# Kernel tuning notes

Hardware: AMD Instinct MI355X
Metric: run time of the kernel (lower is better)

Reference implementation:

```python
import jax
import jax.numpy as jnp
from jax import lax
import numpy as np

D_MODEL = 2048
BATCH = 8
SEQ = 2048
DEPTH = 2

GRID_W = 64
CTX_LEN = 256
EPS = 1e-6

NA_HEAD_DIM = 128
NA_HEADS = D_MODEL // 256
NA_WIDTH = NA_HEADS * NA_HEAD_DIM
NA_WIN_ROWS = 8
NA_WIN_COLS = 16
NA_QCOL_BLOCK = 16
NA_KCOL_BLOCK = NA_QCOL_BLOCK + NA_WIN_COLS

HG_HEADS = D_MODEL // 512
HG_KEY_DIM = 128
HG_VAL_DIM = 128
HG_KEY_WIDTH = HG_HEADS * HG_KEY_DIM
HG_WIDTH = HG_HEADS * HG_VAL_DIM
HG_CHUNK = 64

GM_GROUPS = D_MODEL // 512
GM_GROUP_DIM = 128
GM_WIDTH = GM_GROUPS * GM_GROUP_DIM
GM_CHUNK = 128

MIX_WIDTH = NA_WIDTH + HG_WIDTH + GM_WIDTH
IN_SPLITS = [NA_WIDTH] * 3 + [HG_KEY_WIDTH] * 3 + [HG_WIDTH] * 2 + [GM_WIDTH] * 2
IN_WIDTH = sum(IN_SPLITS)
MLP_HIDDEN = 4 * D_MODEL


def _rmsnorm(x, w):
    xf = x.astype(jnp.float32)
    y = xf * lax.rsqrt(jnp.mean(xf * xf, axis=-1, keepdims=True) + EPS)
    return (y * w.astype(jnp.float32)).astype(x.dtype)


def _ada(cond, w, b):
    m = jnp.einsum('...d,de->...e', jax.nn.silu(cond), w) + b
    return jnp.split(m[..., None, :], 6, axis=-1)


def _modulate(h, shift, scale):
    return h * (1 + scale) + shift


def _split_heads(t, h):
    bsz, n, _ = t.shape
    return t.reshape(bsz, n, h, -1).transpose(0, 2, 1, 3)


def _merge_heads(t):
    bsz, h, n, d = t.shape
    return t.transpose(0, 2, 1, 3).reshape(bsz, n, h * d)


def _dense_attention(q, k, v):
    s = jnp.einsum('bhqd,bhkd->bhqk', q, k).astype(jnp.float32) * (q.shape[-1] ** -0.5)
    p = jax.nn.softmax(s, axis=-1).astype(v.dtype)
    return jnp.einsum('bhqk,bhkd->bhqd', p, v)


def _na_latent(q, k, v, k_ctx, v_ctx, rpb):
    bsz, h, t, dh = q.shape
    rows = t // GRID_W
    kr = min(NA_WIN_ROWS, rows)
    n_cb = GRID_W // NA_QCOL_BLOCK
    scale = dh ** -0.5
    qcol = np.arange(GRID_W).reshape(n_cb, NA_QCOL_BLOCK)
    kstart = np.clip(np.arange(n_cb) * NA_QCOL_BLOCK - NA_WIN_COLS // 2, 0, GRID_W - NA_KCOL_BLOCK)
    kcol = kstart[:, None] + np.arange(NA_KCOL_BLOCK)[None, :]
    wstart = np.clip(qcol - NA_WIN_COLS // 2, 0, GRID_W - NA_WIN_COLS)
    col_valid = (kcol[:, None, :] >= wstart[:, :, None]) & (kcol[:, None, :] < wstart[:, :, None] + NA_WIN_COLS)
    dcol = np.clip(kcol[:, None, :] - qcol[:, :, None], 1 - NA_WIN_COLS, NA_WIN_COLS - 1) + NA_WIN_COLS - 1
    col_bias = rpb.astype(jnp.float32)[:, :, dcol]
    qg = q.reshape(bsz, h, rows, n_cb, NA_QCOL_BLOCK, dh)
    kg = k.reshape(bsz, h, rows, GRID_W, dh)
    vg = v.reshape(bsz, h, rows, GRID_W, dh)
    n_lat = kr * NA_KCOL_BLOCK

    def row_block(r):
        r0 = jnp.clip(r - kr // 2, 0, rows - kr)
        q_r = lax.dynamic_index_in_dim(qg, r, axis=2, keepdims=False)
        k_r = lax.dynamic_slice_in_dim(kg, r0, kr, axis=2)[:, :, :, kcol]
        v_r = lax.dynamic_slice_in_dim(vg, r0, kr, axis=2)[:, :, :, kcol]
        s_lat = jnp.einsum('bhjqd,bhrjkd->bhjqrk', q_r, k_r).astype(jnp.float32) * scale
        drow = r0 + jnp.arange(kr) - r + (NA_WIN_ROWS - 1)
        bias = jnp.take(col_bias, drow, axis=1).transpose(0, 2, 3, 1, 4)
        s_lat = jnp.where(col_valid[:, :, None, :], s_lat + bias, -jnp.inf)
        s_ctx = jnp.einsum('bhjqd,bhcd->bhjqc', q_r, k_ctx).astype(jnp.float32) * scale
        s_all = jnp.concatenate([s_lat.reshape(bsz, h, n_cb, NA_QCOL_BLOCK, n_lat), s_ctx], axis=-1)
        p = jax.nn.softmax(s_all, axis=-1).astype(v.dtype)
        p_lat = p[..., :n_lat].reshape(bsz, h, n_cb, NA_QCOL_BLOCK, kr, NA_KCOL_BLOCK)
        o = (jnp.einsum('bhjqrk,bhrjkd->bhjqd', p_lat, v_r)
             + jnp.einsum('bhjqc,bhcd->bhjqd', p[..., n_lat:], v_ctx))
        return o.reshape(bsz, h, GRID_W, dh)

    o = lax.map(row_block, jnp.arange(rows))
    return o.transpose(1, 2, 0, 3, 4).reshape(bsz, h, t, dh)


def _forget_gate(f_logits, lb):
    lb = lb.reshape(HG_HEADS, 1, HG_KEY_DIM).astype(jnp.float32)
    log_f = jnp.logaddexp(jnp.log(lb), jnp.log1p(-lb) + jax.nn.log_sigmoid(f_logits))
    return log_f, -jnp.expm1(log_f)


def _gla_chunk_scan(q, k, v, log_f, s0):
    bsz, h, t, dk = q.shape
    dv = v.shape[-1]
    n = t // HG_CHUNK

    def chunks(a):
        return a.reshape(bsz, h, n, HG_CHUNK, a.shape[-1]).transpose(2, 0, 1, 3, 4)

    incl = np.tril(np.ones((HG_CHUNK, HG_CHUNK), dtype=bool))[:, :, None]

    def step(s, xs):
        qc, kc, vc, gc = xs
        b = jnp.cumsum(gc, axis=2)
        diff = b[:, :, :, None, :] - b[:, :, None, :, :]
        decay = jnp.exp(jnp.where(incl, diff, -jnp.inf))
        att = jnp.einsum('bhtd,bhsd,bhtsd->bhts', qc, kc, decay)
        o = (jnp.einsum('bhts,bhsv->bhtv', att, vc)
             + jnp.einsum('bhtd,bhdv->bhtv', qc * jnp.exp(b), s))
        b_end = b[:, :, -1:, :]
        s_new = (jnp.exp(b_end[:, :, 0, :, None]) * s
                 + jnp.einsum('bhsd,bhsv->bhdv', kc * jnp.exp(b_end - b), vc))
        return s_new, o

    s_fin, o = lax.scan(step, s0, (chunks(q), chunks(k), chunks(v), chunks(log_f)))
    return o.transpose(1, 2, 0, 3, 4).reshape(bsz, h, t, dv), s_fin


def _gate_norm(o, g, w):
    o = o * lax.rsqrt(jnp.mean(o * o, axis=-1, keepdims=True) + EPS) * w.astype(jnp.float32)
    return (_merge_heads(o) * jax.nn.silu(g.astype(jnp.float32))).astype(g.dtype)


def _hgrn2(parts_c, parts_l, lb_fw, lb_bw, norm_w, need_ctx):
    scale = HG_KEY_DIM ** -0.5

    def prep(parts):
        q, f_fw, f_bw, i, g = parts
        hk = lambda t: _split_heads(t, HG_HEADS).astype(jnp.float32)
        return jax.nn.silu(hk(q)) * scale, hk(f_fw), hk(f_bw), hk(i), g

    qc, fwc, bwc, ic, gc = prep(parts_c)
    ql, fwl, bwl, il, gl = prep(parts_l)
    flip = lambda a: jnp.flip(a, axis=2)
    outs_c, outs_l = [], []
    for fc, fl, lb, rev in ((fwc, fwl, lb_fw, False), (bwc, bwl, lb_bw, True)):
        logf_c, k_c = _forget_gate(fc, lb)
        logf_l, k_l = _forget_gate(fl, lb)
        seq_c = (qc, k_c, ic, logf_c)
        seq_l = (ql, k_l, il, logf_l)
        if rev:
            seq_c = tuple(flip(a) for a in seq_c)
            seq_l = tuple(flip(a) for a in seq_l)
        s0 = jnp.zeros((qc.shape[0], HG_HEADS, HG_KEY_DIM, HG_VAL_DIM), jnp.float32)
        o_c, s_ctx = _gla_chunk_scan(seq_c[0], seq_c[1], seq_c[2], seq_c[3], s0)
        o_l, _ = _gla_chunk_scan(seq_l[0], seq_l[1], seq_l[2], seq_l[3], s_ctx)
        if rev:
            o_c, o_l = flip(o_c), flip(o_l)
        outs_c.append(o_c)
        outs_l.append(o_l)
    out_l = _gate_norm(outs_l[0] + outs_l[1], gl, norm_w)
    out_c = _gate_norm(outs_c[0] + outs_c[1], gc, norm_w) if need_ctx else None
    return out_c, out_l


def _chunk_gmlp(u, v, ln_w, ws, bs):
    bsz, t, _ = u.shape
    n = t // GM_CHUNK
    uf = jax.nn.gelu(u.astype(jnp.float32))
    vf = jax.nn.gelu(v.astype(jnp.float32)).reshape(bsz, n, GM_CHUNK, GM_GROUPS, GM_GROUP_DIM)
    mu = jnp.mean(vf, axis=-1, keepdims=True)
    var = jnp.mean(jnp.square(vf - mu), axis=-1, keepdims=True)
    vn = (vf - mu) * lax.rsqrt(var + EPS) * ln_w.astype(jnp.float32).reshape(GM_GROUPS, GM_GROUP_DIM)
    mixed = jnp.einsum('gpq,bnqgd->bnpgd', ws.astype(jnp.float32), vn) + bs.astype(jnp.float32).T[:, :, None]
    return (uf * mixed.reshape(bsz, t, GM_WIDTH)).astype(u.dtype)


def _token_mixers(hc, hl, w_in, w_out, rpb, lb_fw, lb_bw, hg_norm_w, gm_ln_w, gm_ws, gm_bs, need_ctx):
    dt = hl.dtype
    idx = np.cumsum(IN_SPLITS)[:-1].tolist()
    pc = jnp.split(jnp.einsum('btd,de->bte', hc, w_in), idx, axis=-1)
    pl = jnp.split(jnp.einsum('btd,de->bte', hl, w_in), idx, axis=-1)
    ka_c, va_c = _split_heads(pc[1], NA_HEADS), _split_heads(pc[2], NA_HEADS)
    oa_l = _na_latent(_split_heads(pl[0], NA_HEADS), _split_heads(pl[1], NA_HEADS),
                      _split_heads(pl[2], NA_HEADS), ka_c, va_c, rpb)
    ob_c, ob_l = _hgrn2(pc[3:8], pl[3:8], lb_fw, lb_bw, hg_norm_w, need_ctx)
    oc_l = _chunk_gmlp(pl[8], pl[9], gm_ln_w, gm_ws, gm_bs)
    y_l = jnp.einsum('bte,ed->btd', jnp.concatenate([_merge_heads(oa_l).astype(dt), ob_l.astype(dt), oc_l.astype(dt)], axis=-1), w_out)
    if not need_ctx:
        return None, y_l
    oa_c = _dense_attention(_split_heads(pc[0], NA_HEADS), ka_c, va_c)
    oc_c = _chunk_gmlp(pc[8], pc[9], gm_ln_w, gm_ws, gm_bs)
    y_c = jnp.einsum('bte,ed->btd', jnp.concatenate([_merge_heads(oa_c).astype(dt), ob_c.astype(dt), oc_c.astype(dt)], axis=-1), w_out)
    return y_c, y_l


def _sq_relu_mlp(h, w1, w2):
    a = jax.nn.relu(jnp.einsum('btd,df->btf', h, w1))
    return jnp.einsum('btf,fd->btd', a * a, w2)


def setup_inputs(seed: int = 0) -> dict:
    key = jax.random.key(seed)
    ks = jax.random.split(key, 19)
    nrm = jax.random.normal
    f32 = jnp.float32
    d = D_MODEL
    return {
        "x": nrm(ks[0], (BATCH, SEQ, d), f32),
        "c": nrm(ks[1], (BATCH, d), f32),
        "ctx": nrm(ks[2], (BATCH, CTX_LEN, d), f32),
        "c_ctx": nrm(ks[3], (d,), f32),
        "ada_w": nrm(ks[4], (DEPTH, d, 6 * d), f32) * (0.5 * d ** -0.5),
        "ada_b": 0.02 * nrm(ks[5], (DEPTH, 6 * d), f32),
        "norm1_w": 1.0 + 0.02 * nrm(ks[6], (DEPTH, d), f32),
        "norm2_w": 1.0 + 0.02 * nrm(ks[7], (DEPTH, d), f32),
        "w_in": nrm(ks[8], (DEPTH, d, IN_WIDTH), f32) * d ** -0.5,
        "na_rpb": 0.1 * nrm(ks[9], (DEPTH, NA_HEADS, 2 * NA_WIN_ROWS - 1, 2 * NA_WIN_COLS - 1), f32),
        "hg_lb_logits": 0.5 * nrm(ks[10], (DEPTH, 2, HG_KEY_WIDTH), f32),
        "hg_norm_w": 1.0 + 0.02 * nrm(ks[11], (DEPTH, HG_VAL_DIM), f32),
        "gm_ln_w": 1.0 + 0.02 * nrm(ks[12], (DEPTH, GM_WIDTH), f32),
        "gm_ws": nrm(ks[13], (DEPTH, GM_GROUPS, GM_CHUNK, GM_CHUNK), f32) * GM_CHUNK ** -0.5,
        "gm_bs": 1.0 + 0.02 * nrm(ks[14], (DEPTH, GM_GROUPS, GM_CHUNK), f32),
        "w_out": nrm(ks[15], (DEPTH, MIX_WIDTH, d), f32) * MIX_WIDTH ** -0.5,
        "mlp_w1": nrm(ks[16], (DEPTH, d, MLP_HIDDEN), f32) * d ** -0.5,
        "mlp_w2": nrm(ks[17], (DEPTH, MLP_HIDDEN, d), f32) * MLP_HIDDEN ** -0.5,
        "final_norm_w": 1.0 + 0.02 * nrm(ks[18], (d,), f32),
    }
# ... rest of the reference not shown
```

## Files before the change

### kernel.hip

```cpp
#include <hip/hip_runtime.h>
#include <hip/hip_cooperative_groups.h>
#include <cstdio>
namespace cg = cooperative_groups;

#ifndef ONE_LAUNCH
#define ONE_LAUNCH 1
#endif

#define LAS __attribute__((address_space(3)))
typedef unsigned short bf16_t;
typedef short bf16x8 __attribute__((ext_vector_type(8)));
typedef short s16x4 __attribute__((ext_vector_type(4)));
typedef float f32x4 __attribute__((ext_vector_type(4)));
typedef unsigned u32x4 __attribute__((ext_vector_type(4)));
typedef unsigned u32x2 __attribute__((ext_vector_type(2)));

constexpr int DM = 2048, NB = 8, TL = 2048, CT = 256, ML = NB * TL, MC = NB * CT, MT = ML + MC;
constexpr int NIN = 6656, HID = 8192;
constexpr size_t WT_IN = 0, WT_OUT = (size_t)NIN * DM, WT_1 = WT_OUT + (size_t)DM * DM, WT_2 = WT_1 + (size_t)HID * DM, WT_LAYER = WT_2 + (size_t)DM * HID;
constexpr int LDS_BYTES = 131072 + 64;
constexpr int NPL = 8;
constexpr int NPHASE = 2 + 2 * NPL;
constexpr int C_NAQ = 0, C_NAK = 1024, C_NAV = 2048, C_HQ = 3072, C_HF = 3584, C_HI = 4608, C_HG = 5120, C_GU = 5632, C_GV = 6144;

struct Params {
    const float *x, *c, *ctx, *c_ctx, *ada_w, *ada_b, *n1w, *n2w, *w_in, *rpb, *lb_logits, *hg_nw, *gm_lnw, *gm_ws, *gm_bs, *w_out, *w1, *w2, *fnw;
    float* out;
    float* xc;
    bf16_t* wt;
    bf16_t* h;
    bf16_t* mix;
    bf16_t* big;
    float* mod;
    unsigned* bar;
    bf16_t* ug;
    bf16_t* qfg;
    float* aeg;
    bf16_t* oib;
};
typedef const Params __attribute__((address_space(4)))* KParams;

__device__ __forceinline__ unsigned cvt_pk_bf16(float lo, float hi) { unsigned r; asm("v_cvt_pk_bf16_f32 %0, %1, %2" : "=v"(r) : "v"(lo), "v"(hi)); return r; }
__device__ __forceinline__ float bf2f(bf16_t b) { return __uint_as_float(((unsigned)b) << 16); }
__device__ __forceinline__ float bflo(unsigned w) { return __uint_as_float(w << 16); }
__device__ __forceinline__ float bfhi(unsigned w) { return __uint_as_float(w & 0xffff0000u); }
__device__ __forceinline__ bf16_t f2bf(float f) { return (bf16_t)(cvt_pk_bf16(f, 0.f) & 0xffffu); }
__device__ __forceinline__ void mfma_settle(f32x4& a) { asm volatile("s_nop 7\n\ts_nop 7\n\ts_nop 3" : "+v"(a)); }
__device__ __forceinline__ float rowmax4(float x) {
    auto r = __builtin_amdgcn_permlane16_swap(__float_as_uint(x), __float_as_uint(x), false, false); x = fmaxf(__uint_as_float(r[0]), __uint_as_float(r[1]));
    auto s = __builtin_amdgcn_permlane32_swap(__float_as_uint(x), __float_as_uint(x), false, false); return fmaxf(__uint_as_float(s[0]), __uint_as_float(s[1]));
}
__device__ __forceinline__ float rowsum4(float x) {
    auto r = __builtin_amdgcn_permlane16_swap(__float_as_uint(x), __float_as_uint(x), false, false); x = __uint_as_float(r[0]) + __uint_as_float(r[1]);
    auto s = __builtin_amdgcn_permlane32_swap(__float_as_uint(x), __float_as_uint(x), false, false); return __uint_as_float(s[0]) + __uint_as_float(s[1]);
}
__device__ __forceinline__ void lds_barrier() { asm volatile("s_waitcnt lgkmcnt(0)" ::: "memory"); __builtin_amdgcn_s_barrier(); asm volatile("" ::: "memory"); }
__device__ __forceinline__ int tid_o() { int t = (int)threadIdx.x; asm volatile("" : "+v"(t)); return t; }
__device__ __forceinline__ int bid_o() { int t = (int)blockIdx.x; asm volatile("" : "+s"(t)); return t; }
__device__ __forceinline__ int next_item(unsigned* ctr, volatile LAS unsigned* slot) {
    __syncthreads();
    if (threadIdx.x == 0) *slot = atomicAdd(ctr, 1u);
    __syncthreads();
    return (int)*slot;
}
__device__ __forceinline__ float gelu_tanh(float x) { const float z = 0.7978845608028654f * (x + 0.044715f * x * x * x); return x * __builtin_amdgcn_rcpf(1.0f + __expf(-2.0f * z)); }
__device__ __forceinline__ float silu_f(float x) { return x * __builtin_amdgcn_rcpf(1.0f + __expf(-x)); }

namespace pg8 {
constexpr int BM = 256, BK = 64, HALF = 128, HTB = HALF * BK * 2, STAGE_BYTES = 8 * HTB, NXCD = 8, WGM = 8;
__device__ __forceinline__ int lds_byte(int r, int c) { const int st = (r >> 4) * 2 + (c >> 5), rr = r & 15, cc = c & 31, ob = rr * 64 + cc * 2; return st * 1024 + (ob ^ (((ob >> 9) & 1) << 5)); }
__device__ __forceinline__ void stage_rc(int b, int& R, int& C) { const int st = b / 1024, sb = b % 1024, swz = sb ^ (((sb >> 9) & 1) << 5); R = (st >> 1) * 16 + swz / 64; C = (st & 1) * 32 + (swz % 64) / 2; }
__device__ __forceinline__ int perm32(int rho) { const int n = rho >> 4, i = rho & 15; return 8 * (i >> 2) + 4 * n + (i & 3); }
struct Unit { int pm, pn, ks; };
struct Gemm { const bf16_t* A; const bf16_t* Bt; int M, N, K; int ld; };
struct StaticOrder {
    int nM, nN, nwg, G, c;
    __device__ void init(int M, int N, int G_, int c_) { nM = M / BM; nN = N / BM; nwg = nM * nN; G = G_; c = c_; }
    __device__ bool next(int i, Unit& u) const {
        const long L = (long)i * G + c; if (L >= nwg) return false;
        int wgid = (int)L; { const int q = nwg / NXCD, r = nwg % NXCD, xcd = wgid % NXCD, off = wgid / NXCD; wgid = (xcd < r ? xcd * (q + 1) : r * (q + 1) + (xcd - r) * q) + off; }
        const int nig = WGM * nN, gid = wgid / nig, fm = gid * WGM, gsz = (nM - fm) < WGM ? (nM - fm) : WGM;
        u.pm = fm + ((wgid % nig) % gsz); u.pn = (wgid % nig) / gsz; u.ks = 0; return true;
    }
};

struct InOrder {
    StaticOrder lat; int G, c, ncc, trim;
    __device__ void init(int G_, int c_, int trim_) { lat.init(16384, 6656, G_, c_); G = G_; c = c_; trim = trim_; ncc = trim_ ? 14 : 26; }
    __device__ bool next(int i, Unit& u) const {
        const int L = i * G + c;
        if (L < 1664) return lat.next(i, u);
        const int e = L - 1664; if (e >= 8 * ncc) return false;
        const int cr = e / ncc, ci = e - cr * ncc;
        u.pm = 64 + cr; u.pn = trim ? (ci < 8 ? 4 + ci : 6 + ci) : ci; u.ks = 0; return true;
    }
};
struct SplitOrder {
    int nM, nN, nS, G, c;
    __device__ void init(int M, int N, int nS_, int G_, int c_) { nM = M / BM; nN = N / BM; nS = nS_; G = G_; c = c_; }
    __device__ bool next(int i, Unit& u) const {
        const int L = i * G + c; if (L >= nM * nN * nS) return false;
        u.ks = L / (nM * nN); const int r = L - u.ks * (nM * nN); u.pn = r / nM; u.pm = r - u.pn * nM; return true;
    }
};
template <int ACT  > struct EpiBf16 {
    static constexpr bool PERM = true;
    bf16_t* O; int ldc;
    __device__ __forceinline__ void operator()(const f32x4 (&acc)[2][2][4][2], const Unit& u, int wr, int wc, int fr, int fq) const {
        const int row0 = u.pm * BM + wr * 64 + fr, col0 = u.pn * BM + wc * 32 + 8 * fq;
// ... 187 lines not shown
        const int l = item / 96, cb = item % 96, tx = tid & 31, ty = tid >> 5;
        const float* W = p->ada_w + (size_t)l * 2048 * 12288 + cb * 128 + tx * 4;
        f32x4 acc[9];
#pragma unroll
        for (int r = 0; r < 9; ++r) acc[r] = (f32x4){0.f, 0.f, 0.f, 0.f};
#pragma unroll 8
        for (int dd = 0; dd < 128; ++dd) { const int d = ty * 128 + dd; const f32x4 w = *(const f32x4*)(W + (size_t)d * 12288);
#pragma unroll
            for (int r = 0; r < 9; ++r) acc[r] += sc[r * 2048 + d] * w; }
#pragma unroll
        for (int r = 0; r < 9; ++r)
#pragma unroll
            for (int j = 0; j < 4; ++j) acc[r][j] += __shfl_xor(acc[r][j], 32);
        if ((tid & 32) == 0) { const int wave = tid >> 6;
#pragma unroll
            for (int r = 0; r < 9; ++r) *(LAS f32x4*)&red[(wave * 9 + r) * 128 + tx * 4] = acc[r]; }
        __syncthreads();
        for (int o = tid; o < 9 * 128; o += 512) { const int r = o >> 7, cc = o & 127; float s = 0.f;
#pragma unroll
            for (int w = 0; w < 8; ++w) s += red[(w * 9 + r) * 128 + cc];
            p->mod[((size_t)l * 9 + r) * 12288 + cb * 128 + cc] = s + p->ada_b[l * 12288 + cb * 128 + cc]; }
        __syncthreads();
    }
}

struct TTile { const float* W; bf16_t* Wt; int K, N, tk, tn; };
__device__ __forceinline__ TTile tile_desc(KParams p, int it) {
    TTile t; const int l = it / 3136; int r = it % 3136; size_t off;
    if (r < 832) { t.W = p->w_in + (size_t)l * DM * NIN; t.K = DM; t.N = NIN; off = WT_IN; }
    else if (r < 1088) { r -= 832; t.W = p->w_out + (size_t)l * DM * DM; t.K = DM; t.N = DM; off = WT_OUT; }
    else if (r < 2112) { r -= 1088; t.W = p->w1 + (size_t)l * DM * HID; t.K = DM; t.N = HID; off = WT_1; }
    else { r -= 2112; t.W = p->w2 + (size_t)l * HID * DM; t.K = HID; t.N = DM; off = WT_2; }
    const int ntn = t.N / 128; t.tk = r / ntn; t.tn = r % ntn; t.Wt = p->wt + (size_t)l * WT_LAYER + off; return t;
}
__device__ __forceinline__ void tile_load(f32x4 (&v)[8], const TTile& t, int tid) {
    const int kr = tid >> 5, n4 = tid & 31;
#pragma unroll
    for (int i = 0; i < 8; ++i) v[i] = *(const f32x4*)(t.W + (size_t)(t.tk * 128 + kr + 16 * i) * t.N + t.tn * 128 + n4 * 4);
}
template <class F>
__device__ __forceinline__ void transpose_tiles(KParams p, LAS unsigned char* lds, int n_it, const F& tile_of) {
    const int tid = tid_o();
    LAS float* tile = (LAS float*)lds;
    if (n_it <= 0) return;
    f32x4 v[8];
    TTile cur = tile_desc(p, tile_of(0));
    tile_load(v, cur, tid);
    for (int it = 0; it < n_it; ++it) {
        { const int kr = tid >> 5, n4 = tid & 31;
#pragma unroll
          for (int i = 0; i < 8; ++i) { LAS float* t = tile + (kr + 16 * i) * 129 + n4 * 4; t[0] = v[i][0]; t[1] = v[i][1]; t[2] = v[i][2]; t[3] = v[i][3]; } }
        TTile nxt = cur;
        if (it + 1 < n_it) { nxt = tile_desc(p, tile_of(it + 1)); tile_load(v, nxt, tid); }
        lds_barrier();
        { const int nr = tid >> 4, k8 = tid & 15;
#pragma unroll
          for (int i = 0; i < 4; ++i) { const int n = nr + 32 * i; float f[8];
#pragma unroll
              for (int j = 0; j < 8; ++j) f[j] = tile[(k8 * 8 + j) * 129 + n];
              u32x4 w; w.x = cvt_pk_bf16(f[0], f[1]); w.y = cvt_pk_bf16(f[2], f[3]); w.z = cvt_pk_bf16(f[4], f[5]); w.w = cvt_pk_bf16(f[6], f[7]);
              *(u32x4*)(cur.Wt + (size_t)(cur.tn * 128 + n) * cur.K + cur.tk * 128 + k8 * 8) = w; } }
        lds_barrier();
        cur = nxt;
    }
}
__device__ void prepass(KParams p, LAS unsigned char* lds) {
    const int tid = tid_o(), bid = bid_o();
    if (bid < 192) { ada_prep(p, lds); ada_item(p, bid, lds); }
    const int n_it = bid < 192 ? 14 : 24;
    auto tile_of = [&](int k) { return k < 14 ? k * 256 + bid : 3584 + (k - 14) * 64 + (bid - 192); };
    int it = 0; const int it_end = n_it;
    transpose_tiles(p, lds, it_end, tile_of);
}

__device__ __forceinline__ const float* norm_src(KParams p, int l, bool from_input, int row) {
    return row < ML ? ((from_input ? p->x : p->out) + (size_t)row * DM) : (((from_input || l == 0) ? p->ctx : p->xc) + (size_t)(row - ML) * DM);
}
__device__ __forceinline__ void norm_phase(KParams p, int l, int which  , int M) {
    const int tid = tid_o(), wave = tid >> 6, lane = tid & 63;
    const float* nw = (which ? p->n2w : p->n1w) + l * DM;
    const bool from_input = (l == 0 && which == 0);
    const int g = bid_o() * 8 + wave, row0 = (g >> 8) * 2048 + (g & 255);
    const bool has_ctx = M > ML;
    f32x4 v[8], vn[8], wsc[8], sh[8];
    auto load_mod = [&](int r) { const float* md = p->mod + ((size_t)l * 9 + r) * 12288 + which * 6144;
#pragma unroll
        for (int i = 0; i < 8; ++i) { const int col = 4 * (lane + 64 * i); sh[i] = *(const f32x4*)(md + col); wsc[i] = *(const f32x4*)(nw + col) * (1.0f + *(const f32x4*)(md + 2048 + col)); } };
    auto finish = [&](int row) {
        float ss = 0.f;
#pragma unroll
        for (int i = 0; i < 8; ++i) ss += v[i][0] * v[i][0] + v[i][1] * v[i][1] + v[i][2] * v[i][2] + v[i][3] * v[i][3];
#pragma unroll
        for (int o = 32; o >= 1; o >>= 1) ss += __shfl_xor(ss, o);
        const float rstd = rsqrtf(ss * (1.0f / DM) + 1e-6f);
        bf16_t* dst = p->h + (size_t)row * DM;
#pragma unroll
        for (int i = 0; i < 8; ++i) { const int col = 4 * (lane + 64 * i);
            const f32x4 y = v[i] * rstd * wsc[i] + sh[i];
            u32x2 o; o.x = cvt_pk_bf16(y[0], y[1]); o.y = cvt_pk_bf16(y[2], y[3]); *(u32x2*)(dst + col) = o; } };
#pragma unroll
    for (int i = 0; i < 8; ++i) v[i] = *(const f32x4*)(norm_src(p, l, from_input, row0) + 4 * (lane + 64 * i));
    load_mod(g >> 8);
    for (int k = 0; k < 8; ++k) {
        const int row = row0 + 256 * k;
        if (k + 1 < 8 || has_ctx) { const int nrow = k + 1 < 8 ? row + 256 : ML + g;
#pragma unroll
            for (int i = 0; i < 8; ++i) vn[i] = *(const f32x4*)(norm_src(p, l, from_input, nrow) + 4 * (lane + 64 * i)); }
        finish(row);
#pragma unroll
        for (int i = 0; i < 8; ++i) v[i] = vn[i];
    }
    if (has_ctx) {
        const int row = ML + g;
        load_mod(8);
        const bool fold_mlp = (l == 1 && which == 0), fold_mix = (l == 0 && which == 1);
// ... 52 lines not shown
    LAS bf16_t* QI = (LAS bf16_t*)lds;
    LAS bf16_t* KI = QI + 64 * QS;
    LAS bf16_t* KE = KI + 160 * QS;
    LAS bf16_t* VT = KE + 128 * KES;
    LAS float* F8 = (LAS float*)(VT + 128 * KES);
    LAS bf16_t* QFl = (LAS bf16_t*)(F8 + 1024);
    const int seq = item / 36, n = item - seq * 36;
    const int dir = seq & 1, hh = (seq >> 1) & 3, b = seq >> 3;
    const int dp = lane, tb = wid, I = tb >> 1;
    const int Iw = wid >> 1, vh = wid & 1;
    float lb[2] = {0.f, 0.f};
    if (l == 1) {
#pragma unroll
        for (int e = 0; e < 2; ++e) { const float l0 = p->lb_logits[dir * 512 + hh * 128 + 2 * dp + e], l1 = p->lb_logits[1024 + dir * 512 + hh * 128 + 2 * dp + e]; lb[e] = __builtin_amdgcn_rcpf(1.0f + __expf(l0 - l1)); } }
    const bf16_t* P = p->big;
    bf16_t* ohg = p->h + (size_t)dir * MT * 512;
    const int base = hg_chunk_base(b, dir, n);
    const bool skip_out = (l == 1 && n < 4);
    bf16_t* qfg = p->qfg + (size_t)item * 64 * 128;
    bf16_t* ug = p->ug + (size_t)item * 128 * 128;
    float pr[2][8], qv[2][8], kv[2][8];
    {
        unsigned xw[8], qw[8];
#pragma unroll
        for (int i = 0; i < 8; ++i) { const int tau = 8 * tb + i; const bf16_t* rowp = P + (size_t)(base + (dir ? 63 - tau : tau)) * NIN + hh * 128 + 2 * dp;
            xw[i] = *(const unsigned*)(rowp + C_HF + dir * 512); qw[i] = *(const unsigned*)(rowp + C_HQ); }
#pragma unroll
        for (int e = 0; e < 2; ++e) {
            const float omlb = 1.0f - lb[e];
            float run = 1.0f;
#pragma unroll
            for (int i = 0; i < 8; ++i) {
                const float x = e ? bfhi(xw[i]) : bflo(xw[i]), q = e ? bfhi(qw[i]) : bflo(qw[i]);
                const float ex = __expf(-fabsf(x));
                const float r = __builtin_amdgcn_rcpf(1.0f + ex);
                const float sp = x >= 0.f ? r : ex * r, sn = x >= 0.f ? ex * r : r;
                run *= lb[e] + omlb * sp;
                pr[e][i] = run;
                kv[e][i] = omlb * sn;
                qv[e][i] = q * __builtin_amdgcn_rcpf(1.0f + __expf(-q)) * 0.08838834764831845f;
            }
        }
        typedef float f32x2v __attribute__((ext_vector_type(2)));
        *(LAS f32x2v*)(F8 + tb * 128 + 2 * dp) = (f32x2v){pr[0][7], pr[1][7]};
    }
    { const int tau = tid >> 3, vc = tid & 7; const size_t row = (size_t)(base + (dir ? 63 - tau : tau));
      const bf16_t* srcv = P + row * NIN + C_HI + hh * 128 + 16 * vc;
      const u32x4 w0 = *(const u32x4*)srcv, w1 = *(const u32x4*)(srcv + 8);
      LAS bf16_t* dst = VT + (16 * vc) * KES + (tau ^ (8 * vc));
      dst[0 * KES] = (bf16_t)(w0.x & 0xffffu); dst[1 * KES] = (bf16_t)(w0.x >> 16); dst[2 * KES] = (bf16_t)(w0.y & 0xffffu); dst[3 * KES] = (bf16_t)(w0.y >> 16);
      dst[4 * KES] = (bf16_t)(w0.z & 0xffffu); dst[5 * KES] = (bf16_t)(w0.z >> 16); dst[6 * KES] = (bf16_t)(w0.w & 0xffffu); dst[7 * KES] = (bf16_t)(w0.w >> 16);
      dst[8 * KES] = (bf16_t)(w1.x & 0xffffu); dst[9 * KES] = (bf16_t)(w1.x >> 16); dst[10 * KES] = (bf16_t)(w1.y & 0xffffu); dst[11 * KES] = (bf16_t)(w1.y >> 16);
      dst[12 * KES] = (bf16_t)(w1.z & 0xffffu); dst[13 * KES] = (bf16_t)(w1.z >> 16); dst[14 * KES] = (bf16_t)(w1.w & 0xffffu); dst[15 * KES] = (bf16_t)(w1.w >> 16); }
    lds_barrier();
    {
        typedef float f32x2v __attribute__((ext_vector_type(2)));
        f32x2v F[8];
#pragma unroll
        for (int j = 0; j < 8; ++j) F[j] = *(const LAS f32x2v*)(F8 + j * 128 + 2 * dp);
        const f32x2v one = (f32x2v){1.0f, 1.0f};
        f32x2v eRI = one, eEnd = one, eK[4], hf = one;
#pragma unroll
        for (int j = 0; j < 8; ++j) { if (j < 2 * I) eRI *= F[j]; else eEnd *= F[j]; if (j == tb - 1 && (tb & 1)) hf = F[j]; }
        { f32x2v run = one;
#pragma unroll
          for (int Ip = 0; Ip < 4; ++Ip) { if (Ip > I) run *= F[2 * Ip - 2 < 0 ? 0 : 2 * Ip - 2] * F[2 * Ip - 1 < 0 ? 0 : 2 * Ip - 1]; eK[Ip] = run; } }
        unsigned kew[2][4];
#pragma unroll
        for (int i = 0; i < 8; ++i) {
            const int tau = 8 * tb + i;
            float qi[2], ke[2];
#pragma unroll
            for (int e = 0; e < 2; ++e) { const float ep = pr[e][i] * hf[e]; const float en = __builtin_amdgcn_rcpf(fmaxf(ep, 1.8e-35f)); qi[e] = qv[e][i] * ep; ke[e] = kv[e][i] * en; }
            *(LAS unsigned*)(QI + tau * QS + 2 * dp) = cvt_pk_bf16(qi[0], qi[1]);
            *(LAS unsigned*)(QFl + tau * QS + 2 * dp) = cvt_pk_bf16(qi[0] * eRI[0], qi[1] * eRI[1]);
#pragma unroll
            for (int Ip = 0; Ip < 4; ++Ip) if (Ip >= I) *(LAS unsigned*)(KI + (16 * ((Ip * (Ip + 1)) >> 1) + tau) * QS + 2 * dp) = cvt_pk_bf16(ke[0] * eK[Ip][0], ke[1] * eK[Ip][1]);
            const float k0 = ke[0] * eEnd[0], k1 = ke[1] * eEnd[1];
            if (i & 1) { kew[0][i >> 1] = cvt_pk_bf16(kv[0][i - 1], k0); kew[1][i >> 1] = cvt_pk_bf16(kv[1][i - 1], k1); } else { kv[0][i] = k0; kv[1][i] = k1; }
        }
#pragma unroll
        for (int e = 0; e < 2; ++e) { u32x4 w; w.x = kew[e][0]; w.y = kew[e][1]; w.z = kew[e][2]; w.w = kew[e][3]; *(LAS u32x4*)(KE + (2 * dp + e) * KES + 8 * tb) = w; }
        if (tb == 0) { typedef float f32x2g __attribute__((ext_vector_type(2))); *(f32x2g*)(p->aeg + (size_t)item * 128 + 2 * dp) = (f32x2g){eEnd[0], eEnd[1]}; }
    }
    lds_barrier();
#pragma unroll
    for (int k = 0; k < 4; ++k) { const int g = tid + 512 * k, ln = g & 63, half = (g >> 6) & 1, ks = (g >> 7) & 3, mt = g >> 9;
        const u32x2 w = *(const LAS u32x2*)(QFl + (16 * mt + (ln & 15)) * QS + 32 * ks + 16 * half + 4 * (ln >> 4));
        *(u32x2*)(qfg + (size_t)g * 4) = w; }
    if (!skip_out) {
        const int koff = 16 * ((Iw * (Iw + 1)) >> 1);
        bf16x8 qb[4];
#pragma unroll
        for (int ks = 0; ks < 4; ++ks) qb[ks] = *(const LAS bf16x8*)(QI + (16 * Iw + fr) * QS + 32 * ks + 8 * fq);
        f32x4 at[4];
#pragma unroll
        for (int J = 0; J < 4; ++J) {
            at[J] = (f32x4){0.f, 0.f, 0.f, 0.f};
            if (J <= Iw) {
#pragma unroll
                for (int ks = 0; ks < 4; ++ks) { const bf16x8 a = *(const LAS bf16x8*)(KI + (koff + 16 * J + fr) * QS + 32 * ks + 8 * fq); at[J] = __builtin_amdgcn_mfma_f32_16x16x32_bf16(a, qb[ks], at[J], 0, 0, 0); }
                mfma_settle(at[J]);
                if (J == Iw) {
#pragma unroll
                    for (int r = 0; r < 4; ++r) if (4 * fq + r > fr) at[J][r] = 0.f; }
            }
        }
        u32x4 aw[2];
#pragma unroll
        for (int kp = 0; kp < 2; ++kp) { aw[kp].x = cvt_pk_bf16(at[2 * kp][0], at[2 * kp][1]); aw[kp].y = cvt_pk_bf16(at[2 * kp][2], at[2 * kp][3]); aw[kp].z = cvt_pk_bf16(at[2 * kp + 1][0], at[2 * kp + 1][1]); aw[kp].w = cvt_pk_bf16(at[2 * kp + 1][2], at[2 * kp + 1][3]); }
#pragma unroll
        for (int nt = 0; nt < 4; ++nt) {
            const int vrow = vh * 64 + nt * 16 + fr;
            f32x4 oacc = (f32x4){0.f, 0.f, 0.f, 0.f};
#pragma unroll
            for (int kp = 0; kp < 2; ++kp) {
                const int sw = 8 * (vh * 4 + nt);
                const u32x2 b0 = *(const LAS u32x2*)(VT + vrow * KES + ((32 * kp + 4 * fq) ^ sw)), b1 = *(const LAS u32x2*)(VT + vrow * KES + ((32 * kp + 16 + 4 * fq) ^ sw));
                u32x4 bw; bw.x = b0.x; bw.y = b0.y; bw.z = b1.x; bw.w = b1.y;
                oacc = __builtin_amdgcn_mfma_f32_16x16x32_bf16(__builtin_bit_cast(bf16x8, aw[kp]), __builtin_bit_cast(bf16x8, bw), oacc, 0, 0, 0);
            }
            mfma_settle(oacc);
#pragma unroll
            for (int r = 0; r < 4; ++r) { const int tau = 16 * Iw + 4 * fq + r; const size_t row = (size_t)(base + (dir ? 63 - tau : tau));
                ohg[row * 512 + hh * 128 + vrow] = f2bf(oacc[r]); }
        }
    }
    {
        bf16x8 ka[2];
#pragma unroll
        for (int ks = 0; ks < 2; ++ks) ka[ks] = *(const LAS bf16x8*)(KE + (16 * wid + fr) * KES + 32 * ks + 8 * fq);
#pragma unroll
        for (int nt = 0; nt < 8; ++nt) {
            f32x4 u = (f32x4){0.f, 0.f, 0.f, 0.f};
#pragma unroll
            for (int ks = 0; ks < 2; ++ks) { const bf16x8 bv = *(const LAS bf16x8*)(VT + (16 * nt + fr) * KES + ((32 * ks + 8 * fq) ^ (8 * nt))); u = __builtin_amdgcn_mfma_f32_16x16x32_bf16(ka[ks], bv, u, 0, 0, 0); }
            mfma_settle(u);
            u32x2 o; o.x = cvt_pk_bf16(u[0], u[1]); o.y = cvt_pk_bf16(u[2], u[3]);
            *(u32x2*)(ug + ((nt * 8 + wid) * 64 + lane) * 4) = o;
        }
    }
    lds_barrier();
}

struct HgUA { u32x2 u[8]; f32x4 ae[8]; };
__device__ __forceinline__ void hgB_load_u(HgUA& s, KParams p, int c, int wid, int lane, int fq) {
    const bf16_t* ug = p->ug + (size_t)c * 128 * 128 + (wid * 8 * 64 + lane) * 4;
    const float* ae = p->aeg + (size_t)c * 128 + 4 * fq;
#pragma unroll
    for (int m = 0; m < 8; ++m) { s.u[m] = *(const u32x2*)(ug + m * 256); s.ae[m] = *(const f32x4*)(ae + 16 * m); }
}
__device__ void hgB_seq(KParams p, int l, int seq, LAS unsigned char* lds) {
    const int tid = tid_o(), wid = tid >> 6, lane = tid & 63, fr = lane & 15, fq = lane >> 4;
    const int dir = seq & 1, hh = (seq >> 1) & 3, b = seq >> 3;
    const int vs = wid >> 1, vt = wid & 1;
    bf16_t* oib = p->oib + (size_t)((dir * 4 + hh) * 4 + vs) * MT * 32 + vt * 16 + fr;
    f32x4 S[8];
#pragma unroll
    for (int m = 0; m < 8; ++m) S[m] = (f32x4){0.f, 0.f, 0.f, 0.f};
    const bf16_t* qsrc = p->qfg + (size_t)seq * 36 * 64 * 128 + tid * 16;
    u32x4 qr0[2], qr1[2];
    { const u32x4 a0 = *(const u32x4*)qsrc, a1 = *(const u32x4*)(qsrc + 8);
      *(LAS u32x4*)(lds + tid * 32) = a0; *(LAS u32x4*)(lds + tid * 32 + 16) = a1; }
    qr0[0] = *(const u32x4*)(qsrc + 8192); qr0[1] = *(const u32x4*)(qsrc + 8192 + 8);
    qr1[0] = *(const u32x4*)(qsrc + 2 * 8192); qr1[1] = *(const u32x4*)(qsrc + 2 * 8192 + 8);
    HgUA sA, sB;
    hgB_load_u(sA, p, seq * 36, wid, lane, fq); hgB_load_u(sB, p, seq * 36 + 1, wid, lane, fq);
    auto step = [&](HgUA& s, int n) {
        if (n + 1 < 36) { LAS unsigned char* d = lds + ((n + 1) % 3) * 16384 + tid * 32; *(LAS u32x4*)d = qr0[0]; *(LAS u32x4*)(d + 16) = qr0[1]; }
        qr0[0] = qr1[0]; qr0[1] = qr1[1];
        if (n + 3 < 36) { qr1[0] = *(const u32x4*)(qsrc + (size_t)(n + 3) * 8192); qr1[1] = *(const u32x4*)(qsrc + (size_t)(n + 3) * 8192 + 8); }
        lds_barrier();
        const bool skip_out = (l == 1 && n < 4);
        if (!skip_out) {
            const int base = hg_chunk_base(b, dir, n);
            const LAS unsigned char* qf = lds + (n % 3) * 16384 + lane * 8;
            u32x4 bw[4];
#pragma unroll
            for (int ks = 0; ks < 4; ++ks) { bw[ks].x = cvt_pk_bf16(S[2 * ks][0], S[2 * ks][1]); bw[ks].y = cvt_pk_bf16(S[2 * ks][2], S[2 * ks][3]); bw[ks].z = cvt_pk_bf16(S[2 * ks + 1][0], S[2 * ks + 1][1]); bw[ks].w = cvt_pk_bf16(S[2 * ks + 1][2], S[2 * ks + 1][3]); }
            f32x4 oacc[4];
#pragma unroll
            for (int mt = 0; mt < 4; ++mt) {
                oacc[mt] = (f32x4){0.f, 0.f, 0.f, 0.f};
#pragma unroll
                for (int ks = 0; ks < 4; ++ks) {
                    const u32x2 qa = *(const LAS u32x2*)(qf + ((mt * 4 + ks) * 2 + 0) * 512), qc = *(const LAS u32x2*)(qf + ((mt * 4 + ks) * 2 + 1) * 512);
                    u32x4 aw; aw.x = qa.x; aw.y = qa.y; aw.z = qc.x; aw.w = qc.y;
                    oacc[mt] = __builtin_amdgcn_mfma_f32_16x16x32_bf16(__builtin_bit_cast(bf16x8, aw), __builtin_bit_cast(bf16x8, bw[ks]), oacc[mt], 0, 0, 0);
                }
            }
            asm volatile("s_nop 7\n\ts_nop 7\n\ts_nop 3" : "+v"(oacc[0]), "+v"(oacc[1]), "+v"(oacc[2]), "+v"(oacc[3]));
#pragma unroll
            for (int mt = 0; mt < 4; ++mt)
#pragma unroll
                for (int r = 0; r < 4; ++r) { const int tau = 16 * mt + 4 * fq + r; oib[(size_t)(base + (dir ? 63 - tau : tau)) * 32] = f2bf(oacc[mt][r]); }
        }
#pragma unroll
        for (int m = 0; m < 8; ++m) {
            S[m][0] = S[m][0] * s.ae[m][0] + bflo(s.u[m].x); S[m][1] = S[m][1] * s.ae[m][1] + bfhi(s.u[m].x);
            S[m][2] = S[m][2] * s.ae[m][2] + bflo(s.u[m].y); S[m][3] = S[m][3] * s.ae[m][3] + bfhi(s.u[m].y);
        }
        if (n + 2 < 36) hgB_load_u(s, p, seq * 36 + n + 2, wid, lane, fq);
    };
    for (int n = 0; n < 36; n += 2) { step(sA, n); step(sB, n + 1); }
    asm volatile("s_waitcnt vmcnt(0)" ::: "memory");
    __syncthreads();
    if (threadIdx.x == 0) { __builtin_amdgcn_fence(__ATOMIC_RELEASE, "agent"); asm volatile("s_waitcnt vmcnt(0)" ::: "memory"); __hip_atomic_fetch_add(p->bar + 3456 + 64 * 3 + 16 * l, 1u, __ATOMIC_RELAXED, __HIP_MEMORY_SCOPE_AGENT); }
}

constexpr int VS = 72;
constexpr int NA_KT = 64 * QS * 2, NA_VT = 128 * VS * 2, NA_BUF = NA_KT + NA_VT;
__device__ void na_item(KParams p, int l, int item, LAS unsigned char* lds) {
    const int tid = tid_o(), wid = tid >> 6, lane = tid & 63, fr = lane & 15, fq = lane >> 4;
    LAS float* RPB = (LAS float*)(lds + 2 * NA_BUF);
    const bf16_t* P = p->big;
    const float LOG2E = 1.4426950408889634f;
    const bool is_lat = item < 512;
    int b, hh, g4 = 0;
    if (is_lat) { g4 = item & 7; hh = (item >> 3) & 7; b = item >> 6; } else { const int it = item - 512; hh = it & 7; b = it >> 3; }
    const int j = wid & 3;
    int rq[2] = {0, 0}, r0w[2] = {0, 0}, qtok0[2];
#pragma unroll
    for (int t = 0; t < 2; ++t) {
        if (is_lat) { rq[t] = 4 * g4 + (wid >> 2) + 2 * t; r0w[t] = min(max(rq[t] - 4, 0), 24); qtok0[t] = b * TL + rq[t] * 64 + 16 * j; }
        else qtok0[t] = ML + b * CT + t * 128 + 16 * wid;
    }
    const int r0a = min(max(4 * g4 - 4, 0), 24), r0b = min(max(4 * g4 + 3 - 4, 0), 24);
    const int nlat = is_lat ? (r0b + 8 - r0a) : 0, nst = nlat + 4;
    const int kst = (j == 0) ? 0 : (j == 1) ? 8 : (j == 2) ? 24 : 32;
    if (is_lat) { const float* rp_src = p->rpb + ((size_t)l * 8 + hh) * 465; for (int i = tid; i < 465; i += 512) RPB[i] = rp_src[i] * LOG2E; }
    bf16x8 qb[2][4];
#pragma unroll
    for (int t = 0; t < 2; ++t)
#pragma unroll
        for (int ks = 0; ks < 4; ++ks) qb[t][ks] = *(const bf16x8*)(P + (size_t)(qtok0[t] + fr) * NIN + C_NAQ + hh * 128 + 32 * ks + 8 * fq);
    float m_run[2] = {-INFINITY, -INFINITY}, l_run[2] = {0.f, 0.f};
    f32x4 O[2][8];
#pragma unroll
    for (int t = 0; t < 2; ++t)
#pragma unroll
        for (int m = 0; m < 8; ++m) O[t][m] = (f32x4){0.f, 0.f, 0.f, 0.f};
    const float sc2 = 0.08838834764831845f * LOG2E;
    const int qc = 16 * j + fr, wst = min(max(qc - 8, 0), 48);
    int dcolv[8]; unsigned vmask = 0u;
#pragma unroll
    for (int i = 0; i < 8; ++i) { const int kc2 = kst + 16 * (i >> 2) + 4 * fq + (i & 3); dcolv[i] = min(max(kc2 - qc, -15), 15) + 15; vmask |= ((kc2 >= wst) && (kc2 < wst + 16)) ? (1u << i) : 0u; }
    const int skey = tid >> 3, sc = tid & 7;
    auto stage_tok = [&](int st) { return st < nlat ? (b * TL + (r0a + st) * 64) : (ML + b * CT + 64 * (st - nlat)); };
    auto loadKV = [&](u32x4 (&k)[2], u32x4 (&v)[2], int st) {
        const bf16_t* srow = P + (size_t)(stage_tok(st) + skey) * NIN + hh * 128 + 16 * sc;
        k[0] = *(const u32x4*)(srow + C_NAK); k[1] = *(const u32x4*)(srow + C_NAK + 8);
        v[0] = *(const u32x4*)(srow + C_NAV); v[1] = *(const u32x4*)(srow + C_NAV + 8);
    };
    u32x4 kq0[2], vq0[2];
    loadKV(kq0, vq0, 0);

    for (int st = 0; st < nst; ++st) {
        const bool lat_st = st < nlat;
        const int rk = r0a + st;
        LAS bf16_t* KT = (LAS bf16_t*)(lds + (st & 1) * NA_BUF);
        LAS bf16_t* VT = (LAS bf16_t*)(lds + (st & 1) * NA_BUF + NA_KT);
        { *(LAS u32x4*)(KT + skey * QS + 16 * sc) = kq0[0]; *(LAS u32x4*)(KT + skey * QS + 16 * sc + 8) = kq0[1];
          const u32x4 w0 = vq0[0], w1 = vq0[1];
          LAS bf16_t* dst = VT + (16 * sc) * VS + (skey ^ (8 * sc));
          dst[0 * VS] = (bf16_t)(w0.x & 0xffffu); dst[1 * VS] = (bf16_t)(w0.x >> 16); dst[2 * VS] = (bf16_t)(w0.y & 0xffffu); dst[3 * VS] = (bf16_t)(w0.y >> 16);
          dst[4 * VS] = (bf16_t)(w0.z & 0xffffu); dst[5 * VS] = (bf16_t)(w0.z >> 16); dst[6 * VS] = (bf16_t)(w0.w & 0xffffu); dst[7 * VS] = (bf16_t)(w0.w >> 16);
          dst[8 * VS] = (bf16_t)(w1.x & 0xffffu); dst[9 * VS] = (bf16_t)(w1.x >> 16); dst[10 * VS] = (bf16_t)(w1.y & 0xffffu); dst[11 * VS] = (bf16_t)(w1.y >> 16);
          dst[12 * VS] = (bf16_t)(w1.z & 0xffffu); dst[13 * VS] = (bf16_t)(w1.z >> 16); dst[14 * VS] = (bf16_t)(w1.w & 0xffffu); dst[15 * VS] = (bf16_t)(w1.w >> 16); }
        if (st + 1 < nst) loadKV(kq0, vq0, st + 1);
        lds_barrier();
        bool act[2];
#pragma unroll
        for (int t = 0; t < 2; ++t) act[t] = lat_st ? (rk >= r0w[t] && rk < r0w[t] + 8) : true;
        if (act[0] || act[1]) {
            const int nsub = lat_st ? 1 : 2;
            for (int sub = 0; sub < nsub; ++sub) {
                const int k0 = lat_st ? kst : 32 * sub;
                bf16x8 kf[8];
#pragma unroll
                for (int a = 0; a < 2; ++a)
#pragma unroll
                    for (int ks = 0; ks < 4; ++ks) kf[a * 4 + ks] = *(const LAS bf16x8*)(KT + (k0 + 16 * a + fr) * QS + 32 * ks + 8 * fq);
                float alpha[2]; bf16x8 pb[2];
#pragma unroll
                for (int t = 0; t < 2; ++t) {
                    f32x4 sa[2];
#pragma unroll
                    for (int a = 0; a < 2; ++a) {
                        sa[a] = (f32x4){0.f, 0.f, 0.f, 0.f};
#pragma unroll
                        for (int ks = 0; ks < 4; ++ks) sa[a] = __builtin_amdgcn_mfma_f32_16x16x32_bf16(kf[a * 4 + ks], qb[t][ks], sa[a], 0, 0, 0);
                    }
                    float s2[8];
                    if (lat_st) {
                        const LAS float* rpr = RPB + min(max(rk - rq[t] + 7, 0), 14) * 31;
                        const unsigned vm = act[t] ? vmask : 0u;
#pragma unroll
                        for (int i = 0; i < 8; ++i) s2[i] = rpr[dcolv[i]];
#pragma unroll
                        for (int i = 0; i < 8; ++i) s2[i] = (vm >> i) & 1 ? sa[i >> 2][i & 3] * sc2 + s2[i] : -INFINITY;
                    } else {
#pragma unroll
                        for (int i = 0; i < 8; ++i) s2[i] = sa[i >> 2][i & 3] * sc2;
                    }
                    float mx = s2[0];
#pragma unroll
                    for (int i = 1; i < 8; ++i) mx = fmaxf(mx, s2[i]);
                    mx = rowmax4(mx);
                    const float m_new = fmaxf(m_run[t], mx);
                    const float m_safe = (m_new == -INFINITY) ? 0.f : m_new;
                    alpha[t] = __builtin_amdgcn_exp2f(m_run[t] - m_safe);
                    float ps = 0.f; float pe[8];
#pragma unroll
                    for (int i = 0; i < 8; ++i) { pe[i] = __builtin_amdgcn_exp2f(s2[i] - m_safe); ps += pe[i]; }
                    l_run[t] = l_run[t] * alpha[t] + ps; m_run[t] = m_new;
                    u32x4 pw; pw.x = cvt_pk_bf16(pe[0], pe[1]); pw.y = cvt_pk_bf16(pe[2], pe[3]); pw.z = cvt_pk_bf16(pe[4], pe[5]); pw.w = cvt_pk_bf16(pe[6], pe[7]);
                    pb[t] = __builtin_bit_cast(bf16x8, pw);
                }
#pragma unroll
                for (int m = 0; m < 8; ++m) {
                    const u32x2 a0 = *(const LAS u32x2*)(VT + (16 * m + fr) * VS + ((k0 + 4 * fq) ^ (8 * m))), a1 = *(const LAS u32x2*)(VT + (16 * m + fr) * VS + ((k0 + 16 + 4 * fq) ^ (8 * m)));
                    u32x4 aw; aw.x = a0.x; aw.y = a0.y; aw.z = a1.x; aw.w = a1.y;
#pragma unroll
                    for (int t = 0; t < 2; ++t) { O[t][m] *= alpha[t]; O[t][m] = __builtin_amdgcn_mfma_f32_16x16x32_bf16(__builtin_bit_cast(bf16x8, aw), pb[t], O[t][m], 0, 0, 0); }
                }
            }
        }
    }
#pragma unroll
    for (int t = 0; t < 2; ++t) {
        const float lr = rowsum4(l_run[t]);
        const float inv = 1.0f / lr;
        bf16_t* dst = p->mix + (size_t)(qtok0[t] + fr) * DM + hh * 128 + 4 * fq;
#pragma unroll
        for (int m = 0; m < 8; ++m) { u32x2 o; o.x = cvt_pk_bf16(O[t][m][0] * inv, O[t][m][1] * inv); o.y = cvt_pk_bf16(O[t][m][2] * inv, O[t][m][3] * inv); *(u32x2*)(dst + 16 * m) = o; }
    }
    __syncthreads();
}

__device__ void gm_item(KParams p, int l, int item, LAS unsigned char* lds) {
    const int tid = tid_o(), wid = tid >> 6, lane = tid & 63, fr = lane & 15, fq = lane >> 4;
    LAS bf16_t* VNT = (LAS bf16_t*)lds;
    LAS bf16_t* WS = VNT + 128 * QS;
    const bf16_t* P = p->big;
    const int g = item & 3, row0 = (item >> 2) * 128;
    const int q = tid >> 2, part = tid & 3;
    const int pr = 16 * wid + fr;
    u32x4 vw[4]; f32x4 lwv[8], wsv[8]; u32x2 uwv[8];
    { const bf16_t* src = P + (size_t)(row0 + q) * NIN + C_GV + g * 128;
      const float* lw = p->gm_lnw + l * 512 + g * 128;
      const float* wsrc = p->gm_ws + (((size_t)l * 4 + g) * 128 + q) * 128;
#pragma unroll
      for (int i = 0; i < 4; ++i) { vw[i] = *(const u32x4*)(src + 8 * (part + 4 * i)); lwv[2 * i] = *(const f32x4*)(lw + 8 * (part + 4 * i)); lwv[2 * i + 1] = *(const f32x4*)(lw + 8 * (part + 4 * i) + 4); }
#pragma unroll
      for (int i = 0; i < 8; ++i) wsv[i] = *(const f32x4*)(wsrc + 4 * (part + 4 * i)); }
    const float bsv = p->gm_bs[(l * 4 + g) * 128 + pr];
    const bf16_t* usrc = P + (size_t)(row0 + pr) * NIN + C_GU + g * 128 + 4 * fq;
#pragma unroll
    for (int m = 0; m < 8; ++m) uwv[m] = *(const u32x2*)(usrc + 16 * m);
    {
        float vf[32];
#pragma unroll
        for (int i = 0; i < 4; ++i) { const u32x4 w = vw[i];
            vf[8 * i + 0] = gelu_tanh(bflo(w.x)); vf[8 * i + 1] = gelu_tanh(bfhi(w.x)); vf[8 * i + 2] = gelu_tanh(bflo(w.y)); vf[8 * i + 3] = gelu_tanh(bfhi(w.y));
            vf[8 * i + 4] = gelu_tanh(bflo(w.z)); vf[8 * i + 5] = gelu_tanh(bfhi(w.z)); vf[8 * i + 6] = gelu_tanh(bflo(w.w)); vf[8 * i + 7] = gelu_tanh(bfhi(w.w)); }
        float s = 0.f;
#pragma unroll
        for (int i = 0; i < 32; ++i) s += vf[i];
        s += __shfl_xor(s, 1); s += __shfl_xor(s, 2);
        const float mu = s * (1.0f / 128.0f);
        float qq = 0.f;
#pragma unroll
        for (int i = 0; i < 32; ++i) { const float dlt = vf[i] - mu; qq += dlt * dlt; }
        qq += __shfl_xor(qq, 1); qq += __shfl_xor(qq, 2);
        const float rstd = rsqrtf(qq * (1.0f / 128.0f) + 1e-6f);
        const int qs = q ^ (8 * part);
#pragma unroll
// ... 245 lines not shown
```

Before: 4.068 ms.

## Use lazy online-softmax rescaling in neighbourhood attention and plain syncthreads barriers

```diff
diff --git a/kernel.hip b/kernel.hip
--- a/kernel.hip
+++ b/kernel.hip
@@ -54,7 +54,6 @@
     auto r = __builtin_amdgcn_permlane16_swap(__float_as_uint(x), __float_as_uint(x), false, false); x = __uint_as_float(r[0]) + __uint_as_float(r[1]);
     auto s = __builtin_amdgcn_permlane32_swap(__float_as_uint(x), __float_as_uint(x), false, false); return __uint_as_float(s[0]) + __uint_as_float(s[1]);
 }
-__device__ __forceinline__ void lds_barrier() { asm volatile("s_waitcnt lgkmcnt(0)" ::: "memory"); __builtin_amdgcn_s_barrier(); asm volatile("" ::: "memory"); }
 __device__ __forceinline__ int tid_o() { int t = (int)threadIdx.x; asm volatile("" : "+v"(t)); return t; }
 __device__ __forceinline__ int bid_o() { int t = (int)blockIdx.x; asm volatile("" : "+s"(t)); return t; }
 __device__ __forceinline__ int next_item(unsigned* ctr, volatile LAS unsigned* slot) {
@@ -348,7 +347,7 @@
           for (int i = 0; i < 8; ++i) { LAS float* t = tile + (kr + 16 * i) * 129 + n4 * 4; t[0] = v[i][0]; t[1] = v[i][1]; t[2] = v[i][2]; t[3] = v[i][3]; } }
         TTile nxt = cur;
         if (it + 1 < n_it) { nxt = tile_desc(p, tile_of(it + 1)); tile_load(v, nxt, tid); }
-        lds_barrier();
+        __syncthreads();
         { const int nr = tid >> 4, k8 = tid & 15;
 #pragma unroll
           for (int i = 0; i < 4; ++i) { const int n = nr + 32 * i; float f[8];
@@ -356,7 +355,7 @@
               for (int j = 0; j < 8; ++j) f[j] = tile[(k8 * 8 + j) * 129 + n];
               u32x4 w; w.x = cvt_pk_bf16(f[0], f[1]); w.y = cvt_pk_bf16(f[2], f[3]); w.z = cvt_pk_bf16(f[4], f[5]); w.w = cvt_pk_bf16(f[6], f[7]);
               *(u32x4*)(cur.Wt + (size_t)(cur.tn * 128 + n) * cur.K + cur.tk * 128 + k8 * 8) = w; } }
-        lds_barrier();
+        __syncthreads();
         cur = nxt;
     }
 }
@@ -515,7 +514,7 @@
       dst[4 * KES] = (bf16_t)(w0.z & 0xffffu); dst[5 * KES] = (bf16_t)(w0.z >> 16); dst[6 * KES] = (bf16_t)(w0.w & 0xffffu); dst[7 * KES] = (bf16_t)(w0.w >> 16);
       dst[8 * KES] = (bf16_t)(w1.x & 0xffffu); dst[9 * KES] = (bf16_t)(w1.x >> 16); dst[10 * KES] = (bf16_t)(w1.y & 0xffffu); dst[11 * KES] = (bf16_t)(w1.y >> 16);
       dst[12 * KES] = (bf16_t)(w1.z & 0xffffu); dst[13 * KES] = (bf16_t)(w1.z >> 16); dst[14 * KES] = (bf16_t)(w1.w & 0xffffu); dst[15 * KES] = (bf16_t)(w1.w >> 16); }
-    lds_barrier();
+    __syncthreads();
     {
         typedef float f32x2v __attribute__((ext_vector_type(2)));
         f32x2v F[8];
@@ -546,7 +545,7 @@
         for (int e = 0; e < 2; ++e) { u32x4 w; w.x = kew[e][0]; w.y = kew[e][1]; w.z = kew[e][2]; w.w = kew[e][3]; *(LAS u32x4*)(KE + (2 * dp + e) * KES + 8 * tb) = w; }
         if (tb == 0) { typedef float f32x2g __attribute__((ext_vector_type(2))); *(f32x2g*)(p->aeg + (size_t)item * 128 + 2 * dp) = (f32x2g){eEnd[0], eEnd[1]}; }
     }
-    lds_barrier();
+    __syncthreads();
 #pragma unroll
     for (int k = 0; k < 4; ++k) { const int g = tid + 512 * k, ln = g & 63, half = (g >> 6) & 1, ks = (g >> 7) & 3, mt = g >> 9;
         const u32x2 w = *(const LAS u32x2*)(QFl + (16 * mt + (ln & 15)) * QS + 32 * ks + 16 * half + 4 * (ln >> 4));
@@ -603,7 +602,7 @@
             *(u32x2*)(ug + ((nt * 8 + wid) * 64 + lane) * 4) = o;
         }
     }
-    lds_barrier();
+    __syncthreads();
 }
 
 struct HgUA { u32x2 u[8]; f32x4 ae[8]; };
@@ -633,7 +632,7 @@
         if (n + 1 < 36) { LAS unsigned char* d = lds + ((n + 1) % 3) * 16384 + tid * 32; *(LAS u32x4*)d = qr0[0]; *(LAS u32x4*)(d + 16) = qr0[1]; }
         qr0[0] = qr1[0]; qr0[1] = qr1[1];
         if (n + 3 < 36) { qr1[0] = *(const u32x4*)(qsrc + (size_t)(n + 3) * 8192); qr1[1] = *(const u32x4*)(qsrc + (size_t)(n + 3) * 8192 + 8); }
-        lds_barrier();
+        __syncthreads();
         const bool skip_out = (l == 1 && n < 4);
         if (!skip_out) {
             const int base = hg_chunk_base(b, dir, n);
@@ -731,7 +730,7 @@
           dst[8 * VS] = (bf16_t)(w1.x & 0xffffu); dst[9 * VS] = (bf16_t)(w1.x >> 16); dst[10 * VS] = (bf16_t)(w1.y & 0xffffu); dst[11 * VS] = (bf16_t)(w1.y >> 16);
           dst[12 * VS] = (bf16_t)(w1.z & 0xffffu); dst[13 * VS] = (bf16_t)(w1.z >> 16); dst[14 * VS] = (bf16_t)(w1.w & 0xffffu); dst[15 * VS] = (bf16_t)(w1.w >> 16); }
         if (st + 1 < nst) loadKV(kq0, vq0, st + 1);
-        lds_barrier();
+        __syncthreads();
         bool act[2];
 #pragma unroll
         for (int t = 0; t < 2; ++t) act[t] = lat_st ? (rk >= r0w[t] && rk < r0w[t] + 8) : true;
@@ -744,7 +743,7 @@
                 for (int a = 0; a < 2; ++a)
 #pragma unroll
                     for (int ks = 0; ks < 4; ++ks) kf[a * 4 + ks] = *(const LAS bf16x8*)(KT + (k0 + 16 * a + fr) * QS + 32 * ks + 8 * fq);
-                float alpha[2]; bf16x8 pb[2];
+                bf16x8 pb[2]; float mxv[2], s2keep[2][8]; bool grow = false;
 #pragma unroll
                 for (int t = 0; t < 2; ++t) {
                     f32x4 sa[2];
@@ -770,14 +769,30 @@
 #pragma unroll
                     for (int i = 1; i < 8; ++i) mx = fmaxf(mx, s2[i]);
                     mx = rowmax4(mx);
-                    const float m_new = fmaxf(m_run[t], mx);
-                    const float m_safe = (m_new == -INFINITY) ? 0.f : m_new;
-                    alpha[t] = __builtin_amdgcn_exp2f(m_run[t] - m_safe);
+                    mxv[t] = mx;
+                    grow |= (mx - m_run[t] > 8.0f);
+                    s2keep[t][0] = s2[0]; s2keep[t][1] = s2[1]; s2keep[t][2] = s2[2]; s2keep[t][3] = s2[3]; s2keep[t][4] = s2[4]; s2keep[t][5] = s2[5]; s2keep[t][6] = s2[6]; s2keep[t][7] = s2[7];
+                }
+                if (__builtin_amdgcn_ballot_w64(grow) != 0ull) {
+#pragma unroll
+                    for (int t = 0; t < 2; ++t) {
+                        const float m_new = fmaxf(m_run[t], mxv[t]);
+                        const float m_safe = (m_new == -INFINITY) ? 0.f : m_new;
+                        const float al = __builtin_amdgcn_exp2f(m_run[t] - m_safe);
+                        l_run[t] *= al; m_run[t] = m_new;
+#pragma unroll
+                        for (int m = 0; m < 8; ++m) O[t][m] *= al;
+                    }
+                }
+#pragma unroll
+                for (int t = 0; t < 2; ++t) {
+                    const float m_ref = (m_run[t] == -INFINITY) ? 0.f : m_run[t];
                     float ps = 0.f; float pe[8];
 #pragma unroll
-                    for (int i = 0; i < 8; ++i) { pe[i] = __builtin_amdgcn_exp2f(s2[i] - m_safe); ps += pe[i]; }
-                    l_run[t] = l_run[t] * alpha[t] + ps; m_run[t] = m_new;
+                    for (int i = 0; i < 8; ++i) { pe[i] = __builtin_amdgcn_exp2f(s2keep[t][i] - m_ref); ps += pe[i]; }
+                    l_run[t] += ps;
                     u32x4 pw; pw.x = cvt_pk_bf16(pe[0], pe[1]); pw.y = cvt_pk_bf16(pe[2], pe[3]); pw.z = cvt_pk_bf16(pe[4], pe[5]); pw.w = cvt_pk_bf16(pe[6], pe[7]);
+                    asm volatile("s_nop 4" : "+v"(pw));
                     pb[t] = __builtin_bit_cast(bf16x8, pw);
                 }
 #pragma unroll
@@ -785,7 +800,7 @@
                     const u32x2 a0 = *(const LAS u32x2*)(VT + (16 * m + fr) * VS + ((k0 + 4 * fq) ^ (8 * m))), a1 = *(const LAS u32x2*)(VT + (16 * m + fr) * VS + ((k0 + 16 + 4 * fq) ^ (8 * m)));
                     u32x4 aw; aw.x = a0.x; aw.y = a0.y; aw.z = a1.x; aw.w = a1.y;
 #pragma unroll
-                    for (int t = 0; t < 2; ++t) { O[t][m] *= alpha[t]; O[t][m] = __builtin_amdgcn_mfma_f32_16x16x32_bf16(__builtin_bit_cast(bf16x8, aw), pb[t], O[t][m], 0, 0, 0); }
+                    for (int t = 0; t < 2; ++t) O[t][m] = __builtin_amdgcn_mfma_f32_16x16x32_bf16(__builtin_bit_cast(bf16x8, aw), pb[t], O[t][m], 0, 0, 0);
                 }
             }
         }
```

Result: no change. 4.050 ms, median of 2 (-0.5%).
